# Performance work log

Hardware: AMD Instinct MI355X
Metric: run time of the kernel (lower is better)

The kernel has to match this reference:

```python
"""Hybrid autoregressive decoder trunk with four interleaved token mixers.

Layer i uses token mixer (i mod 4) alone and is followed by a dense squared-ReLU MLP:
  0: chunked spatial-gating MLP (gMLP style, causal 128x128 position mixing per channel group)
  1: short gated convolution (LFM2 style, B * conv3(C * h))
  2: multi-scale causal pooling (PoolFormer style, windows 2/4/8/16 per channel group)
  3: DSA sparse attention (lightning indexer -> top-k -> gathered MLA-style latent MQA attention)
Pre-RMSNorm before every sub-layer, plain residual adds, final RMSNorm. NoPE.

Inputs: x (BATCH, SEQ, D_MODEL) float32 plus per-layer weights (leading dim = number of
layers of that mixer type). Output: (BATCH, SEQ, D_MODEL).
"""
import jax, jax.numpy as jnp
from jax import lax

D_MODEL = 1024
BATCH = 16
SEQ = 4096
DEPTH = 4

N_MIXERS = 4
EPS = 1e-6
D_FF = 4 * D_MODEL

A_CHUNK = 128
A_GROUPS = 8
A_WIDTH = D_MODEL
A_GDIM = A_WIDTH // A_GROUPS

B_WIDTH = D_MODEL
B_KSIZE = 3

C_WINDOWS = (2, 4, 8, 16)
C_GROUPS = len(C_WINDOWS)
C_GDIM = D_MODEL // C_GROUPS

D_HEADS = 16
D_LAT = 128
D_VDIM = D_MODEL // D_HEADS
D_IDX_HEADS = 8
D_IDX_DIM = 64
D_TOPK_MAX = 256
D_QBLOCK = 128
D_SPLITS = (D_HEADS * D_LAT,
            D_HEADS * D_LAT + D_LAT,
            D_HEADS * D_LAT + D_LAT + D_IDX_HEADS * D_IDX_DIM,
            D_HEADS * D_LAT + D_LAT + D_IDX_HEADS * D_IDX_DIM + D_IDX_DIM)
D_IN_COLS = D_SPLITS[-1] + D_IDX_HEADS


def _type_counts():
    return [sum(1 for i in range(DEPTH) if i % N_MIXERS == m) for m in range(N_MIXERS)]


def rmsnorm(x, g):
    xf = x.astype(jnp.float32)
    y = xf * lax.rsqrt(jnp.mean(xf * xf, axis=-1, keepdims=True) + EPS)
    return (y * g.astype(jnp.float32)).astype(x.dtype)


def mixer_chunked_sgu(h, w_in, v_g, w_s, b_s, w_out):
    bsz, L, _ = h.shape
    z = jax.nn.gelu(h @ w_in)
    u, v = jnp.split(z, 2, axis=-1)
    v = rmsnorm(v, v_g)
    n = L // A_CHUNK
    v = v.reshape(bsz, n, A_CHUNK, A_GROUPS, A_GDIM)
    causal = jnp.tril(jnp.ones((A_CHUNK, A_CHUNK), dtype=bool))
    ws = jnp.where(causal[None], w_s, jnp.zeros_like(w_s)).astype(v.dtype)
    s = jnp.einsum('gts,bnsgc->bntgc', ws, v) + b_s.T.astype(v.dtype)[None, None, :, :, None]
    s = s.reshape(bsz, L, A_WIDTH)
    return (u * s) @ w_out


def mixer_short_conv(h, w_in, conv_w, w_out):
    bg, cg, hv = jnp.split(h @ w_in, 3, axis=-1)
    z = cg * hv
    y = lax.conv_general_dilated(z, conv_w.astype(z.dtype), window_strides=(1,),
                                 padding=[(B_KSIZE - 1, 0)],
                                 dimension_numbers=('NWC', 'WIO', 'NWC'),
                                 feature_group_count=B_WIDTH)
    return (bg * y) @ w_out


def mixer_multiscale_pool(h, w_in, w_grp, scale):
    bsz, L, _ = h.shape
    z = h @ w_in
    zf = z.astype(jnp.float32).reshape(bsz, L, C_GROUPS, C_GDIM)
    cs = jnp.cumsum(zf, axis=1)
    cs = jnp.concatenate([jnp.zeros_like(cs[:, :1]), cs], axis=1)
    t = jnp.arange(L)
    pooled = []
    for g, w in enumerate(C_WINDOWS):
        lo = jnp.maximum(t + 1 - w, 0)
        seg = cs[:, 1:, g] - cs[:, lo, g]
        cnt = (t + 1 - lo).astype(jnp.float32)
        pooled.append(seg / cnt[None, :, None])
    pooled = jnp.stack(pooled, axis=2) - zf
    y = jnp.einsum('blgc,gcd->blgd', pooled.astype(z.dtype), w_grp)
    return y.reshape(bsz, L, D_MODEL) * scale


def mixer_dsa(h, w_in, kv_g, w_uv, w_out):
    bsz, L, _ = h.shape
    topk = min(D_TOPK_MAX, L // 4)
    q, c, qi, ki, wi = jnp.split(h @ w_in, list(D_SPLITS), axis=-1)
    q = q.reshape(bsz, L, D_HEADS, D_LAT)
    c = rmsnorm(c, kv_g)
    qi = qi.reshape(bsz, L, D_IDX_HEADS, D_IDX_DIM)
    wi = wi * (D_IDX_HEADS ** -0.5 * D_IDX_DIM ** -0.5)
    n_blk = L // D_QBLOCK
    key_pos = jnp.arange(L)

    def to_blocks(a):
        return a.reshape(bsz, n_blk, D_QBLOCK, *a.shape[2:]).swapaxes(0, 1)

    def block(args):
        qb, qib, wib, blk = args
        qpos = blk * D_QBLOCK + jnp.arange(D_QBLOCK)
        logits = jnp.einsum('bthd,bsd->bths', qib, ki)
        score = jnp.einsum('bths,bth->bts', jax.nn.relu(logits).astype(jnp.float32),
                           wib.astype(jnp.float32))
        causal = key_pos[None, :] <= qpos[:, None]
        score = jnp.where(causal[None], score, -jnp.inf)
        _, idx = lax.top_k(score, topk)
        kv_sel = jax.vmap(lambda cb, ib: cb[ib])(c, idx)
        valid = idx <= qpos[None, :, None]
        att = jnp.einsum('bthd,btkd->bthk', qb, kv_sel).astype(jnp.float32) * (D_LAT ** -0.5)
        att = jnp.where(valid[:, :, None, :], att, -jnp.inf)
        p = jax.nn.softmax(att, axis=-1).astype(c.dtype)
        return jnp.einsum('bthk,btkd->bthd', p, kv_sel)

    o = lax.map(block, (to_blocks(q), to_blocks(qi), to_blocks(wi), jnp.arange(n_blk)))
    o = o.swapaxes(0, 1).reshape(bsz, L, D_HEADS, D_LAT)
    o = jnp.einsum('blhc,hcv->blhv', o, w_uv).reshape(bsz, L, D_HEADS * D_VDIM)
    return o @ w_out


def channel_mlp(h, w1, w2):
    a = jax.nn.relu(h @ w1)
    return (a * a) @ w2


def setup_inputs(seed: int = 0) -> dict:
    key = jax.random.key(seed)
    ks = iter(jax.random.split(key, 32))
    nA, nB, nC, nD = _type_counts()
    f32 = jnp.float32

    def nrm(shape, scale):
        return jax.random.normal(next(ks), shape, f32) * scale

    def gain(shape):
        return 1.0 + 0.02 * jax.random.normal(next(ks), shape, f32)

    return {
        "x": jax.random.normal(next(ks), (BATCH, SEQ, D_MODEL), f32),
        "norm_mix_g": gain((DEPTH, D_MODEL)),
        "norm_mlp_g": gain((DEPTH, D_MODEL)),
        "final_g": gain((D_MODEL,)),
        "a_w_in": nrm((nA, D_MODEL, 2 * A_WIDTH), D_MODEL ** -0.5),
        "a_v_g": gain((nA, A_WIDTH)),
        "a_w_s": nrm((nA, A_GROUPS, A_CHUNK, A_CHUNK), A_CHUNK ** -0.5),
        "a_b_s": gain((nA, A_GROUPS, A_CHUNK)),
        "a_w_out": nrm((nA, A_WIDTH, D_MODEL), A_WIDTH ** -0.5),
        "b_w_in": nrm((nB, D_MODEL, 3 * B_WIDTH), D_MODEL ** -0.5),
        "b_conv_w": nrm((nB, B_KSIZE, 1, B_WIDTH), B_KSIZE ** -0.5),
        "b_w_out": nrm((nB, B_WIDTH, D_MODEL), B_WIDTH ** -0.5),
        "c_w_in": nrm((nC, D_MODEL, D_MODEL), D_MODEL ** -0.5),
        "c_w_grp": nrm((nC, C_GROUPS, C_GDIM, C_GDIM), C_GDIM ** -0.5),
        "c_scale": gain((nC, D_MODEL)),
        "d_w_in": nrm((nD, D_MODEL, D_IN_COLS), D_MODEL ** -0.5),
        "d_kv_g": gain((nD, D_LAT)),
        "d_w_uv": nrm((nD, D_HEADS, D_LAT, D_VDIM), D_LAT ** -0.5),
        "d_w_out": nrm((nD, D_HEADS * D_VDIM, D_MODEL), (D_HEADS * D_VDIM) ** -0.5),
        "mlp_w1": nrm((DEPTH, D_MODEL, D_FF), D_MODEL ** -0.5),
        "mlp_w2": nrm((DEPTH, D_FF, D_MODEL), D_FF ** -0.5),
    }


def reference(x, norm_mix_g, norm_mlp_g, final_g, a_w_in, a_v_g, a_w_s, a_b_s, a_w_out,
              b_w_in, b_conv_w, b_w_out, c_w_in, c_w_grp, c_scale,
              d_w_in, d_kv_g, d_w_uv, d_w_out, mlp_w1, mlp_w2):
    for i in range(DEPTH):
        m, j = i % N_MIXERS, i // N_MIXERS
        h = rmsnorm(x, norm_mix_g[i])
        if m == 0:
            y = mixer_chunked_sgu(h, a_w_in[j], a_v_g[j], a_w_s[j], a_b_s[j], a_w_out[j])
        elif m == 1:
            y = mixer_short_conv(h, b_w_in[j], b_conv_w[j], b_w_out[j])
        elif m == 2:
            y = mixer_multiscale_pool(h, c_w_in[j], c_w_grp[j], c_scale[j])
        else:
            y = mixer_dsa(h, d_w_in[j], d_kv_g[j], d_w_uv[j], d_w_out[j])
        x = x + y
        x = x + channel_mlp(rmsnorm(x, norm_mlp_g[i]), mlp_w1[i], mlp_w2[i])
    return rmsnorm(x, final_g)
```

## Files before the change

### kernel.hip

```cpp
#include <hip/hip_runtime.h>
#include <hip/hip_cooperative_groups.h>
#include <cstdio>
namespace cg = cooperative_groups;

#ifndef PROBE_DUP
#define PROBE_DUP 0
#endif
#ifndef TOPK_HIST
#define TOPK_HIST 1
#endif
#ifndef PROBE_TOPK
#define PROBE_TOPK 0
#endif
#define LAS __attribute__((address_space(3)))
typedef unsigned short bf16_t;
typedef short bf16x8 __attribute__((ext_vector_type(8)));
typedef float f32x4 __attribute__((ext_vector_type(4)));
typedef float f32x2 __attribute__((ext_vector_type(2)));
typedef unsigned u32x4 __attribute__((ext_vector_type(4)));
typedef unsigned u32x2 __attribute__((ext_vector_type(2)));
typedef unsigned short u16x4 __attribute__((ext_vector_type(4)));

constexpr int MTOK = 65536, DM = 1024, SEQ = 4096;
constexpr size_t MiB = 1ull << 20;
constexpr size_t WS_XB = 0;
constexpr size_t WS_BIG = 128 * MiB;
constexpr size_t WS_CN = 640 * MiB;
constexpr size_t WS_IDX = 656 * MiB;
constexpr size_t WS_SS = 800 * MiB;
constexpr size_t WS_BAR = 688 * MiB;
constexpr size_t WS_W = 692 * MiB;
constexpr size_t W_A_IN = WS_W + 0 * MiB, W_A_OUT = WS_W + 4 * MiB, W_A_S = WS_W + 6 * MiB, W_B_IN = WS_W + 7 * MiB, W_B_OUT = WS_W + 13 * MiB,
                 W_C_IN = WS_W + 15 * MiB, W_C_GRP = WS_W + 17 * MiB, W_D_IN = WS_W + 18 * MiB, W_D_COMB = WS_W + 24 * MiB, W_1 = WS_W + 28 * MiB, W_2 = WS_W + 60 * MiB;
constexpr int DSA_LD = 2816;
constexpr int LDS_BYTES = 131072 + 1024 + 8192;
constexpr int NPHASE = 47;

struct Params {
    const float *x, *norm_mix_g, *norm_mlp_g, *final_g, *a_w_in, *a_v_g, *a_w_s, *a_b_s, *a_w_out, *b_w_in, *b_conv_w, *b_w_out, *c_w_in, *c_w_grp, *c_scale,
        *d_w_in, *d_kv_g, *d_w_uv, *d_w_out, *mlp_w1, *mlp_w2;
    float* out; unsigned char* ws; int ph_lo, ph_hi;
};

__device__ __forceinline__ unsigned cvt_pk_bf16(float lo, float hi) { unsigned r; asm volatile("v_cvt_pk_bf16_f32 %0, %1, %2" : "=v"(r) : "v"(lo), "v"(hi)); return r; }
__device__ __forceinline__ int opaque_tid(int wv) { int l; asm volatile("v_mbcnt_lo_u32_b32 %0, -1, 0\n\tv_mbcnt_hi_u32_b32 %0, -1, %0" : "=v"(l)); return wv * 64 + l; }
__device__ __forceinline__ float bflo(unsigned w) { return __uint_as_float(w << 16); }
__device__ __forceinline__ float bfhi(unsigned w) { return __uint_as_float(w & 0xffff0000u); }
__device__ __forceinline__ float wave_sum(float v) {
#pragma unroll
    for (int o = 32; o; o >>= 1) v += __shfl_xor(v, o);
    return v;
}
__device__ __forceinline__ float sum16(const float* p) { const f32x4 a = *(const f32x4*)p, b = *(const f32x4*)(p + 4), c = *(const f32x4*)(p + 8), d = *(const f32x4*)(p + 12);
    return (((a[0] + a[1]) + (a[2] + a[3])) + ((b[0] + b[1]) + (b[2] + b[3]))) + (((c[0] + c[1]) + (c[2] + c[3])) + ((d[0] + d[1]) + (d[2] + d[3]))); }
__device__ __forceinline__ float xrow16_max(float x) {
    auto s = __builtin_amdgcn_permlane16_swap(__float_as_uint(x), __float_as_uint(x), false, false);
    x = fmaxf(__uint_as_float(s[0]), __uint_as_float(s[1]));
    auto t = __builtin_amdgcn_permlane32_swap(__float_as_uint(x), __float_as_uint(x), false, false);
    return fmaxf(__uint_as_float(t[0]), __uint_as_float(t[1]));
}
__device__ __forceinline__ float xrow16_sum(float x) {
    auto s = __builtin_amdgcn_permlane16_swap(__float_as_uint(x), __float_as_uint(x), false, false);
    x = __uint_as_float(s[0]) + __uint_as_float(s[1]);
    auto t = __builtin_amdgcn_permlane32_swap(__float_as_uint(x), __float_as_uint(x), false, false);
    return __uint_as_float(t[0]) + __uint_as_float(t[1]);
}
__device__ __forceinline__ unsigned off_b(unsigned row, unsigned ch) { return 256u * row + 16u * (ch ^ (((row & 3) << 2) | ((row >> 2) & 3))); }
__device__ __forceinline__ bf16x8 tr_read2(unsigned a0, unsigned a1) {
    u16x4 lo, hi;
    asm volatile("ds_read_b64_tr_b16 %0, %2\n\tds_read_b64_tr_b16 %1, %3\n\ts_waitcnt lgkmcnt(0)" : "=&v"(lo), "=&v"(hi) : "v"(a0), "v"(a1) : "memory");
    bf16x8 r; r[0] = (short)lo[0]; r[1] = (short)lo[1]; r[2] = (short)lo[2]; r[3] = (short)lo[3]; r[4] = (short)hi[0]; r[5] = (short)hi[1]; r[6] = (short)hi[2]; r[7] = (short)hi[3];
    return r;
}
__device__ __forceinline__ void tr_read8(const unsigned (&a)[8], bf16x8 (&r)[4]) {
    u16x4 v0, v1, v2, v3, v4, v5, v6, v7;
    asm volatile("ds_read_b64_tr_b16 %0, %8\n\tds_read_b64_tr_b16 %1, %9\n\tds_read_b64_tr_b16 %2, %10\n\tds_read_b64_tr_b16 %3, %11\n\t"
                 "ds_read_b64_tr_b16 %4, %12\n\tds_read_b64_tr_b16 %5, %13\n\tds_read_b64_tr_b16 %6, %14\n\tds_read_b64_tr_b16 %7, %15\n\ts_waitcnt lgkmcnt(0)"
                 : "=&v"(v0), "=&v"(v1), "=&v"(v2), "=&v"(v3), "=&v"(v4), "=&v"(v5), "=&v"(v6), "=&v"(v7)
                 : "v"(a[0]), "v"(a[1]), "v"(a[2]), "v"(a[3]), "v"(a[4]), "v"(a[5]), "v"(a[6]), "v"(a[7]) : "memory");
    const u16x4 lo[4] = {v0, v2, v4, v6}, hi[4] = {v1, v3, v5, v7};
#pragma unroll
    for (int i = 0; i < 4; ++i) { r[i][0] = (short)lo[i][0]; r[i][1] = (short)lo[i][1]; r[i][2] = (short)lo[i][2]; r[i][3] = (short)lo[i][3]; r[i][4] = (short)hi[i][0]; r[i][5] = (short)hi[i][1]; r[i][6] = (short)hi[i][2]; r[i][7] = (short)hi[i][3]; }
}

namespace pg8 {
constexpr int BM = 256, BK = 64, HALF = 128, HTB = HALF * BK * 2, STAGE_BYTES = 8 * HTB, NXCD = 8, WGM = 8;
__device__ __forceinline__ int lds_byte(int r, int c) { const int st = (r >> 4) * 2 + (c >> 5), rr = r & 15, cc = c & 31, ob = rr * 64 + cc * 2; return st * 1024 + (ob ^ (((ob >> 9) & 1) << 5)); }
__device__ __forceinline__ void stage_rc(int b, int& R, int& C) { const int st = b / 1024, sb = b % 1024, swz = sb ^ (((sb >> 9) & 1) << 5); R = (st >> 1) * 16 + swz / 64; C = (st & 1) * 32 + (swz % 64) / 2; }
__device__ __forceinline__ int perm32(int rho) { const int n = rho >> 4, i = rho & 15; return 8 * (i >> 2) + 4 * n + (i & 3); }
struct Unit { int pm, pn; };
struct Gemm { const bf16_t* A; const bf16_t* Bt; int M, N, K, lda, apn; };
struct StaticOrder {
    int nM, nN, nwg, G, c;
    __device__ void init(int M, int N, int G_, int c_) { nM = M / BM; nN = N / BM; nwg = nM * nN; G = G_; c = c_; }
    __device__ bool next(int i, Unit& u) const {
        const long L = (long)i * G + c; if (L >= nwg) return false;
        int wgid = (int)L; { const int q = nwg / NXCD, r = nwg % NXCD, xcd = wgid % NXCD, off = wgid / NXCD; wgid = (xcd < r ? xcd * (q + 1) : r * (q + 1) + (xcd - r) * q) + off; }
        const int nig = WGM * nN, gid = wgid / nig, fm = gid * WGM, gsz = (nM - fm) < WGM ? (nM - fm) : WGM;
        u.pm = fm + ((wgid % nig) % gsz); u.pn = (wgid % nig) / gsz; return true;
    }
};

__device__ __forceinline__ float gelu_tanh(float x) {
    const float y = 0.7978845608f * (x + 0.044715f * x * x * x);
    const float e = __builtin_amdgcn_exp2f(-2.885390082f * y);
    return x * __builtin_amdgcn_rcpf(1.0f + e);
}
struct EpiAct {
    static constexpr bool PERM = true;
    bf16_t* O; int ldc; const float* ss_in; float* ssv; int ACT;
    __device__ __forceinline__ void operator()(const f32x4 (&acc)[2][2][4][2], const Unit& u, int wr, int wc, int fr, int fq) const {
        const int row0 = u.pm * BM + wr * 64 + fr, col0 = u.pn * BM + wc * 32 + 8 * fq;
        float rsv[2][4];
#pragma unroll
        for (int ai = 0; ai < 2; ++ai)
#pragma unroll
            for (int m = 0; m < 4; ++m) {
                const f32x4 pz = *(const f32x4*)(ss_in + (size_t)(row0 + ai * HALF + m * 16) * 16 + 4 * fq);
// ... 145 lines not shown
    PG8_WAIT_V(0);
    if (wr == 0) PG8_BAR;
    PG8_BAR;
#undef PG8_SA
#undef PG8_SB
#undef PG8_STAGE
#undef PG8_LDA
#undef PG8_LDB
#undef PG8_MMA
#undef PG8_WAIT_V
#undef PG8_WAIT_L
#undef PG8_BAR
#undef PG8_SCHED
}
}

__device__ void transpose_convert(int gw, int nw, int lane, const float* W, int K, int N, int Npad, bf16_t* Wt, int ldt, const float* rowgain, const float* colgain) {
    const int kb_n = K / 16, units = kb_n * (Npad / 256);
    for (int u = gw; u < units; u += nw) {
        const int k0 = (u % kb_n) * 16, n = (u / kb_n) * 256 + 4 * lane;
        f32x4 v[16];
        if (n < N) {
#pragma unroll
            for (int i = 0; i < 16; ++i) v[i] = *(const f32x4*)(W + (size_t)(k0 + i) * N + n);
            if (rowgain) {
#pragma unroll
                for (int i = 0; i < 16; ++i) v[i] *= rowgain[k0 + i];
            }
            if (colgain) { const f32x4 cgv = *(const f32x4*)(colgain + n);
#pragma unroll
                for (int i = 0; i < 16; ++i) v[i] *= cgv; }
        } else {
#pragma unroll
            for (int i = 0; i < 16; ++i) v[i] = (f32x4){0.f, 0.f, 0.f, 0.f};
        }
#pragma unroll
        for (int j = 0; j < 4; ++j) {
            u32x4 w0, w1; w0.x = cvt_pk_bf16(v[0][j], v[1][j]); w0.y = cvt_pk_bf16(v[2][j], v[3][j]); w0.z = cvt_pk_bf16(v[4][j], v[5][j]); w0.w = cvt_pk_bf16(v[6][j], v[7][j]);
            w1.x = cvt_pk_bf16(v[8][j], v[9][j]); w1.y = cvt_pk_bf16(v[10][j], v[11][j]); w1.z = cvt_pk_bf16(v[12][j], v[13][j]); w1.w = cvt_pk_bf16(v[14][j], v[15][j]);
            u32x4* dst = (u32x4*)(Wt + (size_t)(n + j) * ldt + k0); dst[0] = w0; dst[1] = w1;
        }
    }
}

__device__ void phase_prologue(const Params& p, LAS unsigned char* lds, int wv) {
    unsigned char* ws = p.ws;
    const int tid = opaque_tid(wv), lane = tid & 63, wave = tid >> 6;
    const int gw = blockIdx.x * 8 + wave, nw = gridDim.x * 8;
    const size_t gtid = (size_t)blockIdx.x * 512 + tid, gsz = (size_t)gridDim.x * 512;
    float* ss = (float*)(ws + WS_SS);
    bf16_t* xb = (bf16_t*)(ws + WS_XB);
    for (int row2 = (blockIdx.x * 8 + wave) * 2; row2 < MTOK; row2 += gridDim.x * 16) {
        f32x4 xv[2][4];
#pragma unroll
        for (int k = 0; k < 2; ++k)
#pragma unroll
            for (int i = 0; i < 4; ++i) xv[k][i] = ((const f32x4*)(p.x + (size_t)(row2 + k) * DM))[lane + 64 * i];
#pragma unroll
        for (int k = 0; k < 2; ++k) { const int row = row2 + k; float sq = 0.f;
#pragma unroll
            for (int i = 0; i < 4; ++i) { const f32x4 v = xv[k][i]; sq += (v[0] * v[0] + v[1] * v[1]) + (v[2] * v[2] + v[3] * v[3]);
                u32x2 w; w.x = cvt_pk_bf16(v[0], v[1]); w.y = cvt_pk_bf16(v[2], v[3]); *(u32x2*)(xb + (size_t)row * DM + (lane + 64 * i) * 4) = w; }
            sq = wave_sum(sq);
            if (lane < 16) ss[(size_t)row * 16 + lane] = lane == 0 ? sq : 0.f; }
    }
    transpose_convert(gw, nw, lane, p.a_w_in, 1024, 2048, 2048, (bf16_t*)(ws + W_A_IN), 1024, p.norm_mix_g + 0 * DM, nullptr);
    transpose_convert(gw, nw, lane, p.a_w_out, 1024, 1024, 1024, (bf16_t*)(ws + W_A_OUT), 1024, nullptr, nullptr);
    transpose_convert(gw, nw, lane, p.b_w_in, 1024, 3072, 3072, (bf16_t*)(ws + W_B_IN), 1024, p.norm_mix_g + 1 * DM, nullptr);
    transpose_convert(gw, nw, lane, p.b_w_out, 1024, 1024, 1024, (bf16_t*)(ws + W_B_OUT), 1024, nullptr, nullptr);
    transpose_convert(gw, nw, lane, p.c_w_in, 1024, 1024, 1024, (bf16_t*)(ws + W_C_IN), 1024, p.norm_mix_g + 2 * DM, nullptr);
    for (int g = 0; g < 4; ++g)
        transpose_convert(gw, nw, lane, p.c_w_grp + (size_t)g * 65536, 256, 256, 256, (bf16_t*)(ws + W_C_GRP) + (size_t)g * 65536, 256, nullptr, p.c_scale + g * 256);
    transpose_convert(gw, nw, lane, p.d_w_in, 1024, 2760, DSA_LD, (bf16_t*)(ws + W_D_IN), 1024, p.norm_mix_g + 3 * DM, nullptr);
    for (int l = 0; l < 4; ++l) {
        transpose_convert(gw, nw, lane, p.mlp_w1 + (size_t)l * 4194304, 1024, 4096, 4096, (bf16_t*)(ws + W_1) + (size_t)l * 4194304, 1024, p.norm_mlp_g + l * DM, nullptr);
        transpose_convert(gw, nw, lane, p.mlp_w2 + (size_t)l * 4194304, 4096, 1024, 1024, (bf16_t*)(ws + W_2) + (size_t)l * 4194304, 4096, nullptr, nullptr);
    }
    { bf16_t* wsm = (bf16_t*)(ws + W_A_S);
      for (size_t i = gtid; i < (size_t)8 * 128 * 128; i += gsz) { const int s = (int)(i & 127), t = (int)((i >> 7) & 127); const float v = (s <= t) ? p.a_w_s[i] : 0.f; wsm[i] = (bf16_t)(cvt_pk_bf16(v, 0.f) & 0xffffu); } }
    { bf16_t* wc = (bf16_t*)(ws + W_D_COMB);
      for (int u = gw; u < 256 * 4; u += nw) {
          const int k0 = (u >> 2) * 8, n = (u & 3) * 256 + 4 * lane, h = k0 >> 7;
          const float* uv = p.d_w_uv + (size_t)k0 * 64; const float* wo = p.d_w_out + (size_t)h * 64 * 1024 + n;
          f32x4 a[8];
#pragma unroll
          for (int i = 0; i < 8; ++i) a[i] = (f32x4){0.f, 0.f, 0.f, 0.f};
#pragma unroll 4
          for (int v = 0; v < 64; ++v) { const f32x4 w4 = *(const f32x4*)(wo + (size_t)v * 1024);
#pragma unroll
              for (int i = 0; i < 8; ++i) a[i] += w4 * uv[i * 64 + v]; }
#pragma unroll
          for (int j = 0; j < 4; ++j) {
              u32x4 w; w.x = cvt_pk_bf16(a[0][j], a[1][j]); w.y = cvt_pk_bf16(a[2][j], a[3][j]); w.z = cvt_pk_bf16(a[4][j], a[5][j]); w.w = cvt_pk_bf16(a[6][j], a[7][j]);
              *(u32x4*)(wc + (size_t)(n + j) * 2048 + k0) = w; } } }
}

__device__ void phase_sgu(const Params& p, LAS unsigned char* lds, int wv) {
    unsigned char* ws = p.ws;
    const int tid = opaque_tid(wv), lane = tid & 63, wave = __builtin_amdgcn_readfirstlane(tid >> 6), g4 = lane >> 4, l15 = lane & 15, q = l15 >> 2, pp = lane & 3;
    const bf16_t* z = (const bf16_t*)(ws + WS_BIG); bf16_t* us = (bf16_t*)(ws + WS_BIG + 256 * MiB);
    const float* ssv = (const float*)(ws + WS_SS) + (size_t)9 * MTOK * 16; const bf16_t* wsm = (const bf16_t*)(ws + W_A_S);
    const unsigned ldsbase = (unsigned)(size_t)(unsigned char*)lds;
    for (int unit = blockIdx.x; unit < 4096; unit += gridDim.x) {
        const int g = unit & 7, chunk = unit >> 3; const size_t row0 = (size_t)chunk * 128;
#pragma unroll
        for (int i = 0; i < 4; ++i) {
            const int e = tid + 512 * i, r = e >> 4, ch = e & 15;
            const u32x4 raw = *(const u32x4*)(z + (row0 + r) * 2048 + 1024 + g * 128 + ch * 8);
            const float rs = rsqrtf(sum16(ssv + (row0 + r) * 16) * (1.0f / 1024.0f) + 1e-6f);
            const f32x4 g0 = *(const f32x4*)(p.a_v_g + g * 128 + ch * 8), g1 = *(const f32x4*)(p.a_v_g + g * 128 + ch * 8 + 4);
            u32x4 o;
            o.x = cvt_pk_bf16(bflo(raw.x) * rs * g0[0], bfhi(raw.x) * rs * g0[1]); o.y = cvt_pk_bf16(bflo(raw.y) * rs * g0[2], bfhi(raw.y) * rs * g0[3]);
            o.z = cvt_pk_bf16(bflo(raw.z) * rs * g1[0], bfhi(raw.z) * rs * g1[1]); o.w = cvt_pk_bf16(bflo(raw.w) * rs * g1[2], bfhi(raw.w) * rs * g1[3]);
            *(LAS u32x4*)(lds + (r >> 5) * 8192 + off_b(r & 31, ch)) = o;
        }
        __syncthreads();
        const int t = 16 * wave + l15, nks = (wave >> 1) + 1;
        const float bias = p.a_b_s[g * 128 + t]; const size_t rowg = row0 + t;
        u32x2 uu8[8];
#pragma unroll
        for (int ct = 0; ct < 8; ++ct) uu8[ct] = *(const u32x2*)(z + rowg * 2048 + g * 128 + 16 * ct + 4 * g4);
        f32x4 acc[8];
#pragma unroll
        for (int ct = 0; ct < 8; ++ct) acc[ct] = (f32x4){0.f, 0.f, 0.f, 0.f};
        for (int ks = 0; ks < nks; ++ks) {
            const bf16x8 Bw = *(const bf16x8*)(wsm + ((size_t)g * 128 + t) * 128 + 32 * ks + 8 * g4);
#pragma unroll
            for (int cb = 0; cb < 2; ++cb) {
                unsigned ad[8]; bf16x8 Av[4];
#pragma unroll
                for (int i = 0; i < 4; ++i) { const int ct = 4 * cb + i;
                    ad[2 * i] = ldsbase + ks * 8192 + off_b(8 * g4 + q, 2 * ct + (pp >> 1)) + 8 * (pp & 1); ad[2 * i + 1] = ldsbase + ks * 8192 + off_b(8 * g4 + 4 + q, 2 * ct + (pp >> 1)) + 8 * (pp & 1); }
                tr_read8(ad, Av);
#pragma unroll
                for (int i = 0; i < 4; ++i) acc[4 * cb + i] = __builtin_amdgcn_mfma_f32_16x16x32_bf16(Av[i], Bw, acc[4 * cb + i], 0, 0, 0);
            }
        }
#pragma unroll
        for (int ct = 0; ct < 8; ++ct) {
            const u32x2 uu = uu8[ct];
            u32x2 o; o.x = cvt_pk_bf16(bflo(uu.x) * (acc[ct][0] + bias), bfhi(uu.x) * (acc[ct][1] + bias)); o.y = cvt_pk_bf16(bflo(uu.y) * (acc[ct][2] + bias), bfhi(uu.y) * (acc[ct][3] + bias));
            *(u32x2*)(us + rowg * 1024 + g * 128 + 16 * ct + 4 * g4) = o;
        }
        __syncthreads();
    }
}

__device__ void phase_conv(const Params& p, int wv) {
    unsigned char* ws = p.ws; const bf16_t* bch = (const bf16_t*)(ws + WS_BIG); bf16_t* gated = (bf16_t*)(ws + WS_BIG + 384 * MiB);
    const size_t gtid = (size_t)blockIdx.x * 512 + opaque_tid(wv), gsz = (size_t)gridDim.x * 512;
    for (size_t it = gtid; it < (size_t)4096 * 128; it += gsz) {
        const int ch = (int)(it & 127) * 8, rb = (int)(it >> 7); const int r0 = rb * 16;
        float w0[8], w1[8], w2[8], zm2[8], zm1[8];
#pragma unroll
        for (int j = 0; j < 8; ++j) { w0[j] = p.b_conv_w[ch + j]; w1[j] = p.b_conv_w[1024 + ch + j]; w2[j] = p.b_conv_w[2048 + ch + j]; zm2[j] = 0.f; zm1[j] = 0.f; }
        const int tpos0 = r0 & (SEQ - 1);
        for (int d = 2; d >= 1; --d) {
            if (tpos0 - d >= 0) {
                const bf16_t* rp = bch + (size_t)(r0 - d) * 3072; const u32x4 c = *(const u32x4*)(rp + 1024 + ch), h = *(const u32x4*)(rp + 2048 + ch);
                float zz[8] = {bflo(c.x) * bflo(h.x), bfhi(c.x) * bfhi(h.x), bflo(c.y) * bflo(h.y), bfhi(c.y) * bfhi(h.y), bflo(c.z) * bflo(h.z), bfhi(c.z) * bfhi(h.z), bflo(c.w) * bflo(h.w), bfhi(c.w) * bfhi(h.w)};
#pragma unroll
                for (int j = 0; j < 8; ++j) { if (d == 2) zm2[j] = zz[j]; else zm1[j] = zz[j]; }
            }
        }
        for (int r4 = r0; r4 < r0 + 16; r4 += 4) {
            u32x4 bq[4], cq[4], hq[4];
#pragma unroll
            for (int k = 0; k < 4; ++k) { const bf16_t* rp = bch + (size_t)(r4 + k) * 3072; bq[k] = *(const u32x4*)(rp + ch); cq[k] = *(const u32x4*)(rp + 1024 + ch); hq[k] = *(const u32x4*)(rp + 2048 + ch); }
#pragma unroll
            for (int k = 0; k < 4; ++k) {
                const u32x4 b = bq[k], c = cq[k], h = hq[k];
                float zz[8] = {bflo(c.x) * bflo(h.x), bfhi(c.x) * bfhi(h.x), bflo(c.y) * bflo(h.y), bfhi(c.y) * bfhi(h.y), bflo(c.z) * bflo(h.z), bfhi(c.z) * bfhi(h.z), bflo(c.w) * bflo(h.w), bfhi(c.w) * bfhi(h.w)};
                float bb[8] = {bflo(b.x), bfhi(b.x), bflo(b.y), bfhi(b.y), bflo(b.z), bfhi(b.z), bflo(b.w), bfhi(b.w)};
                float o[8];
#pragma unroll
                for (int j = 0; j < 8; ++j) { o[j] = bb[j] * (w0[j] * zm2[j] + w1[j] * zm1[j] + w2[j] * zz[j]); zm2[j] = zm1[j]; zm1[j] = zz[j]; }
                u32x4 w; w.x = cvt_pk_bf16(o[0], o[1]); w.y = cvt_pk_bf16(o[2], o[3]); w.z = cvt_pk_bf16(o[4], o[5]); w.w = cvt_pk_bf16(o[6], o[7]);
                *(u32x4*)(gated + (size_t)(r4 + k) * 1024 + ch) = w;
            }
        }
    }
}

__device__ __forceinline__ void ld8(const bf16_t* ptr, float (&f)[8]) {
    const u32x4 v = *(const u32x4*)ptr; f[0] = bflo(v.x); f[1] = bfhi(v.x); f[2] = bflo(v.y); f[3] = bfhi(v.y); f[4] = bflo(v.z); f[5] = bfhi(v.z); f[6] = bflo(v.w); f[7] = bfhi(v.w);
}
__device__ void phase_pool(const Params& p, int wv) {
    unsigned char* ws = p.ws; const bf16_t* z = (const bf16_t*)(ws + WS_BIG); bf16_t* pooled = (bf16_t*)(ws + WS_BIG + 128 * MiB);
    const size_t gtid = (size_t)blockIdx.x * 512 + opaque_tid(wv), gsz = (size_t)gridDim.x * 512;
    for (size_t it = gtid; it < (size_t)2048 * 128; it += gsz) {
        const int lane = (int)(it & 63), wv = (int)(it >> 6), chunk = (wv & 3) * 32 + (lane & 31), rb = (wv >> 2) * 2 + (lane >> 5);
        const int ch = chunk * 8, w = 2 << (ch >> 8), r0 = rb * 32;
        float S[8];
#pragma unroll
        for (int j = 0; j < 8; ++j) S[j] = 0.f;
        const int tpos0 = r0 & (SEQ - 1);
        for (int d = 1; d <= w; ++d) {
            if (tpos0 - d >= 0) { float f[8]; ld8(z + (size_t)(r0 - d) * 1024 + ch, f);
#pragma unroll
                for (int j = 0; j < 8; ++j) S[j] += f[j]; }
        }
        for (int r4 = r0; r4 < r0 + 32; r4 += 4) {
            u32x4 fa[4], oa[4];
#pragma unroll
            for (int k = 0; k < 4; ++k) { const int r = r4 + k; fa[k] = *(const u32x4*)(z + (size_t)r * 1024 + ch);
                const int rr = ((r & (SEQ - 1)) - w >= 0) ? r - w : r; oa[k] = *(const u32x4*)(z + (size_t)rr * 1024 + ch); }
#pragma unroll
            for (int k = 0; k < 4; ++k) {
                const int r = r4 + k, tpos = r & (SEQ - 1);
                float f[8] = {bflo(fa[k].x), bfhi(fa[k].x), bflo(fa[k].y), bfhi(fa[k].y), bflo(fa[k].z), bfhi(fa[k].z), bflo(fa[k].w), bfhi(fa[k].w)};
#pragma unroll
                for (int j = 0; j < 8; ++j) S[j] += f[j];
                if (tpos - w >= 0) { float o[8] = {bflo(oa[k].x), bfhi(oa[k].x), bflo(oa[k].y), bfhi(oa[k].y), bflo(oa[k].z), bfhi(oa[k].z), bflo(oa[k].w), bfhi(oa[k].w)};
#pragma unroll
                    for (int j = 0; j < 8; ++j) S[j] -= o[j]; }
                const int cnt = (tpos + 1 < w) ? tpos + 1 : w; const float inv = 1.0f / (float)cnt;
                u32x4 o; o.x = cvt_pk_bf16(S[0] * inv - f[0], S[1] * inv - f[1]); o.y = cvt_pk_bf16(S[2] * inv - f[2], S[3] * inv - f[3]);
                o.z = cvt_pk_bf16(S[4] * inv - f[4], S[5] * inv - f[5]); o.w = cvt_pk_bf16(S[6] * inv - f[6], S[7] * inv - f[7]);
                *(u32x4*)(pooled + (size_t)r * 1024 + ch) = o;
            }
        }
    }
}

__device__ __forceinline__ int cnt_ge8(const unsigned* v, unsigned cand) {
    unsigned long long m0, m1, m2, m3, m4, m5, m6, m7;
    asm("v_cmp_le_u32_e64 %0, %8, %9\n\tv_cmp_le_u32_e64 %1, %8, %10\n\tv_cmp_le_u32_e64 %2, %8, %11\n\tv_cmp_le_u32_e64 %3, %8, %12\n\t"
        "v_cmp_le_u32_e64 %4, %8, %13\n\tv_cmp_le_u32_e64 %5, %8, %14\n\tv_cmp_le_u32_e64 %6, %8, %15\n\tv_cmp_le_u32_e64 %7, %8, %16"
        : "=&s"(m0), "=&s"(m1), "=&s"(m2), "=&s"(m3), "=&s"(m4), "=&s"(m5), "=&s"(m6), "=&s"(m7)
        : "s"(cand), "v"(v[0]), "v"(v[1]), "v"(v[2]), "v"(v[3]), "v"(v[4]), "v"(v[5]), "v"(v[6]), "v"(v[7]));
    return (__builtin_popcountll(m0) + __builtin_popcountll(m1)) + (__builtin_popcountll(m2) + __builtin_popcountll(m3)) +
           (__builtin_popcountll(m4) + __builtin_popcountll(m5)) + (__builtin_popcountll(m6) + __builtin_popcountll(m7));
}
__device__ __forceinline__ void hist_find(LAS unsigned* hist, int lane, int target, int& bin, int& above) {
    const u32x4 h = *(LAS u32x4*)(hist + 4 * lane);
    const int tot = (int)(h.x + h.y + h.z + h.w);
    int suf = tot;
#pragma unroll
    for (int o = 1; o < 64; o <<= 1) { const int t = __shfl_down(suf, o); if (lane + o < 64) suf += t; }
    const int excl = suf - tot;
    const bool mine = (excl < target) && (suf >= target);
    int b, ab, c = excl;
    if (c + (int)h.w >= target) { b = 3; ab = c; } else { c += (int)h.w;
        if (c + (int)h.z >= target) { b = 2; ab = c; } else { c += (int)h.z;
            if (c + (int)h.y >= target) { b = 1; ab = c; } else { c += (int)h.y; b = 0; ab = c; } } }
    const unsigned long long m = __ballot(mine);
    const int src = m ? (int)__ffsll((long long)m) - 1 : 0;
    bin = __builtin_amdgcn_readlane(4 * lane + b, src); above = __builtin_amdgcn_readlane(ab, src);
}
__device__ void phase_topk(const Params& p, LAS unsigned char* lds, int wv) {
    unsigned char* ws = p.ws;
    const int tid = opaque_tid(wv), lane = tid & 63, wave = __builtin_amdgcn_readfirstlane(tid >> 6), g4 = lane >> 4, l15 = lane & 15;
    const bf16_t* din = (const bf16_t*)(ws + WS_BIG); bf16_t* cn = (bf16_t*)(ws + WS_CN); unsigned short* idx = (unsigned short*)(ws + WS_IDX);
    LAS unsigned short* S16 = (LAS unsigned short*)lds;
    constexpr int SROW = 4112;
    { const float kg0 = p.d_kv_g[2 * lane], kg1 = p.d_kv_g[2 * lane + 1];
      for (int row4 = (blockIdx.x * 8 + wave) * 4; row4 < MTOK; row4 += gridDim.x * 32) {
        unsigned raw[4];
#pragma unroll
        for (int j = 0; j < 4; ++j) raw[j] = *(const unsigned*)(din + (size_t)(row4 + j) * DSA_LD + 2048 + 2 * lane);
#pragma unroll
        for (int j = 0; j < 4; ++j) { const float a = bflo(raw[j]), b = bfhi(raw[j]);
            const float sq = wave_sum(a * a + b * b); const float rs = rsqrtf(sq * (1.0f / 128.0f) + 1e-6f);
            *(unsigned*)(cn + (size_t)(row4 + j) * 128 + 2 * lane) = cvt_pk_bf16(a * rs * kg0, b * rs * kg1); }
      } }
    for (int unit = blockIdx.x; unit < 4096; unit += gridDim.x) {
        const bool tiled = (4096 % (2 * (int)gridDim.x)) == 0;
        const int pi = tiled ? (unit / (2 * (int)gridDim.x)) * (int)gridDim.x + (unit % (int)gridDim.x) : (unit >> 1), hi = tiled ? (unit / (int)gridDim.x) & 1 : (unit & 1);
        const int b = pi >> 7, cc = pi & 127, qt = hi ? 255 - cc : cc, qpos0 = qt * 16; const size_t rowq0 = (size_t)b * SEQ + qpos0;
        bf16x8 Aq[8][2]; float wv[8][4];
#pragma unroll
        for (int pr = 0; pr < 8; ++pr) {
            const int qg = pr >> 1, hh = pr & 1;
            const bf16_t* base = din + (rowq0 + 4 * qg + (l15 >> 2)) * DSA_LD + 2176 + (4 * hh + (l15 & 3)) * 64;
            Aq[pr][0] = *(const bf16x8*)(base + 8 * g4); Aq[pr][1] = *(const bf16x8*)(base + 32 + 8 * g4);
            const u32x2 wr = *(const u32x2*)(din + (rowq0 + 4 * qg + g4) * DSA_LD + 2752 + 4 * hh);
            wv[pr][0] = bflo(wr.x) * 0.04419417382f; wv[pr][1] = bfhi(wr.x) * 0.04419417382f; wv[pr][2] = bflo(wr.y) * 0.04419417382f; wv[pr][3] = bfhi(wr.y) * 0.04419417382f;
        }
        const int nkt = (qpos0 + 15) / 16 + 1;
        {
        bf16x8 B0[4], B1[4], N0[4], N1[4];
#pragma unroll
        for (int j = 0; j < 4; ++j) { const int kt = (wave + 8 * j < nkt) ? wave + 8 * j : 0;
            const bf16_t* kb = din + ((size_t)b * SEQ + 16 * kt + l15) * DSA_LD + 2688;
            B0[j] = *(const bf16x8*)(kb + 8 * g4); B1[j] = *(const bf16x8*)(kb + 32 + 8 * g4); }
        for (int kt0 = wave; kt0 < nkt; kt0 += 32) {
#pragma unroll
            for (int j = 0; j < 4; ++j) { const int kt = (kt0 + 32 + 8 * j < nkt) ? kt0 + 32 + 8 * j : 0;
                const bf16_t* kb = din + ((size_t)b * SEQ + 16 * kt + l15) * DSA_LD + 2688;
                N0[j] = *(const bf16x8*)(kb + 8 * g4); N1[j] = *(const bf16x8*)(kb + 32 + 8 * g4); }
#pragma unroll
            for (int j = 0; j < 4; ++j) {
                const int kt = kt0 + 8 * j;
                if (kt < nkt) {
#pragma unroll
                    for (int qg = 0; qg < 4; ++qg) {
                        float part = 0.f;
#pragma unroll
                        for (int hh = 0; hh < 2; ++hh) {
                            const int pr = 2 * qg + hh;
                            f32x4 c = (f32x4){0.f, 0.f, 0.f, 0.f};
                            c = __builtin_amdgcn_mfma_f32_16x16x32_bf16(Aq[pr][0], B0[j], c, 0, 0, 0);
                            c = __builtin_amdgcn_mfma_f32_16x16x32_bf16(Aq[pr][1], B1[j], c, 0, 0, 0);
                            part += (fmaxf(c[0], 0.f) * wv[pr][0] + fmaxf(c[1], 0.f) * wv[pr][1]) + (fmaxf(c[2], 0.f) * wv[pr][2] + fmaxf(c[3], 0.f) * wv[pr][3]);
                        }
                        const _Float16 hsc = (_Float16)(part + 0.0f);
                        S16[(4 * qg + g4) * SROW + 16 * kt + l15] = __builtin_bit_cast(unsigned short, hsc);
                    }
                }
            }
#pragma unroll
            for (int j = 0; j < 4; ++j) { B0[j] = N0[j]; B1[j] = N1[j]; }
        }
        }
        __syncthreads();
        for (int qi2 = 0; qi2 < 2; ++qi2) {
            const int ql = wave + 8 * qi2;
            const int qpos = qpos0 + ql, n = qpos + 1; unsigned short* out = idx + (rowq0 + ql) * 256;
            int lk = lane; asm volatile("" : "+v"(lk));
            if (n <= 256) {
#pragma unroll
                for (int i = 0; i < 4; ++i) { const int j = lane + 64 * i; out[j] = (unsigned short)(j < n ? j : 0xFFFF); }
            } else {
                unsigned u[64];
                const int ni = (n + 63) >> 6;
#pragma unroll
                for (int blk = 0; blk < 8; ++blk) {
                    if (blk * 8 < ni) {
#pragma unroll
                        for (int i = blk * 8; i < blk * 8 + 8; ++i) { const int key = lk + 64 * i; unsigned bits = S16[ql * SROW + key]; bits ^= (bits & 0x8000u) ? 0xFFFFu : 0x8000u; u[i] = key < n ? bits : 0u; }
                    } else {
#pragma unroll
                        for (int i = blk * 8; i < blk * 8 + 8; ++i) u[i] = 0u;
                    }
                }
#if TOPK_HIST
                LAS unsigned* hist = (LAS unsigned*)(lds + 131600 + wave * 1024);
                int b1, above1, b2, above2;
                *(LAS u32x4*)(hist + 4 * lane) = (u32x4){0u, 0u, 0u, 0u};
#pragma unroll
                for (int blk = 0; blk < 8; ++blk) {
                    if (blk * 8 < ni) {
#pragma unroll
                        for (int i = blk * 8; i < blk * 8 + 8; ++i) (void)__hip_atomic_fetch_add(hist + (u[i] >> 8), 1u, __ATOMIC_RELAXED, __HIP_MEMORY_SCOPE_WORKGROUP);
                    }
                }
                hist_find(hist, lane, 256, b1, above1);
                *(LAS u32x4*)(hist + 4 * lane) = (u32x4){0u, 0u, 0u, 0u};
#pragma unroll
                for (int blk = 0; blk < 8; ++blk) {
                    if (blk * 8 < ni) {
#pragma unroll
                        for (int i = blk * 8; i < blk * 8 + 8; ++i) { if ((int)(u[i] >> 8) == b1) (void)__hip_atomic_fetch_add(hist + (u[i] & 255u), 1u, __ATOMIC_RELAXED, __HIP_MEMORY_SCOPE_WORKGROUP); }
                    }
                }
                hist_find(hist, lane, 256 - above1, b2, above2);
                const unsigned T = ((unsigned)b1 << 8) | (unsigned)b2;
                const int G = above1 + above2;
#else
                unsigned T = 0u;
                for (int bit = 15; bit >= 0; --bit) {
                    const unsigned cand = __builtin_amdgcn_readfirstlane(T | (1u << bit)); int cnt = 0;
#pragma unroll
                    for (int blk = 0; blk < 8; ++blk) {
                        if (blk * 8 < ni) cnt += cnt_ge8(&u[blk * 8], cand);
                    }
                    if (cnt >= 256) T = cand;
                }
                int G = 0;
#pragma unroll
                for (int i = 0; i < 64; ++i) G += __popcll(__ballot(u[i] > T));
#endif
                const int need = 256 - G; int base = 0, tie_seen = 0;
                const unsigned long long ltmask = (1ull << lane) - 1ull;
#pragma unroll
                for (int blk = 0; blk < 8; ++blk) {
                    if (blk * 8 < ni) {
#pragma unroll
                        for (int i = blk * 8; i < blk * 8 + 8; ++i) {
                            const bool gt = u[i] > T, eq = u[i] == T;
                            const unsigned long long meq = __ballot(eq);
                            const bool sel = gt || (eq && (tie_seen + __popcll(meq & ltmask)) < need);
                            const unsigned long long msel = __ballot(sel);
                            if (sel) out[base + __popcll(msel & ltmask)] = (unsigned short)(lk + 64 * i);
                            base += __popcll(msel); tie_seen += __popcll(meq);
                        }
                    }
                }
            }
        }
        __syncthreads();
    }
}

__device__ void phase_attn(const Params& p, LAS unsigned char* lds, bool dry, int wv) {
    unsigned char* ws = p.ws;
    const int tid = opaque_tid(wv), lane = tid & 63, wave = __builtin_amdgcn_readfirstlane(tid >> 6), g4 = lane >> 4, l15 = lane & 15, q = l15 >> 2, pp = lane & 3;
    bf16_t* din = (bf16_t*)(ws + WS_BIG); const bf16_t* cn = (const bf16_t*)(ws + WS_CN); const unsigned short* idx = (const unsigned short*)(ws + WS_IDX);
    LAS unsigned char* wl = lds + wave * 8192; const unsigned wbase = (unsigned)(size_t)(unsigned char*)lds + wave * 8192;
    const float scale = 0.08838834764f;
    for (int Q = blockIdx.x * 8 + wave; Q < MTOK; Q += gridDim.x * 8) {
        const int b = Q >> 12, qpos = Q & (SEQ - 1); const int nvalid = qpos + 1 < 256 ? qpos + 1 : 256;
        bf16_t* qrow = din + (size_t)Q * DSA_LD;
        bf16x8 Bq[4];
#pragma unroll
        for (int s = 0; s < 4; ++s) Bq[s] = *(const bf16x8*)(qrow + l15 * 128 + 32 * s + 8 * g4);
        f32x4 O[8];
#pragma unroll
        for (int mt = 0; mt < 8; ++mt) O[mt] = (f32x4){0.f, 0.f, 0.f, 0.f};
        float mrun = -1e30f, lrun = 0.f;
        unsigned kid[16];
#pragma unroll
        for (int i = 0; i < 16; ++i) { const int slot = i * 16 + l15; const unsigned v = idx[(size_t)Q * 256 + slot]; kid[i] = slot < nvalid ? v : 0u; }
        bf16x8 A[2][4], An[2][4];
#pragma unroll
        for (int tl = 0; tl < 2; ++tl) { const bf16_t* crow = cn + ((size_t)b * SEQ + kid[tl]) * 128;
#pragma unroll
            for (int s = 0; s < 4; ++s) A[tl][s] = *(const bf16x8*)(crow + 32 * s + 8 * g4); }
#pragma unroll
        for (int ck = 0; ck < 8; ++ck) {
            if (ck * 32 < nvalid) {
                if (ck < 7) {
#pragma unroll
                    for (int tl = 0; tl < 2; ++tl) { const bf16_t* crow = cn + ((size_t)b * SEQ + kid[(ck < 7 ? ck + 1 : ck) * 2 + tl]) * 128;
#pragma unroll
                        for (int s = 0; s < 4; ++s) An[tl][s] = *(const bf16x8*)(crow + 32 * s + 8 * g4); }
                }
                f32x4 S0 = (f32x4){0.f, 0.f, 0.f, 0.f}, S1 = (f32x4){0.f, 0.f, 0.f, 0.f};
#pragma unroll
                for (int s = 0; s < 4; ++s) { S0 = __builtin_amdgcn_mfma_f32_16x16x32_bf16(A[0][s], Bq[s], S0, 0, 0, 0); S1 = __builtin_amdgcn_mfma_f32_16x16x32_bf16(A[1][s], Bq[s], S1, 0, 0, 0); }
#pragma unroll
                for (int tl = 0; tl < 2; ++tl)
#pragma unroll
                    for (int s = 0; s < 4; ++s) *(LAS bf16x8*)(wl + off_b(16 * tl + l15, 4 * s + g4)) = A[tl][s];
                float sv[8];
#pragma unroll
                for (int j = 0; j < 4; ++j) { const int s0 = ck * 32 + 4 * g4 + j; sv[j] = s0 < nvalid ? S0[j] * scale : -1e30f; sv[4 + j] = (s0 + 16) < nvalid ? S1[j] * scale : -1e30f; }
                float cm = fmaxf(fmaxf(fmaxf(sv[0], sv[1]), fmaxf(sv[2], sv[3])), fmaxf(fmaxf(sv[4], sv[5]), fmaxf(sv[6], sv[7])));
                cm = xrow16_max(cm);
                const float mn = fmaxf(mrun, cm), alpha = __expf(mrun - mn);
                float pv[8], ps = 0.f;
#pragma unroll
                for (int j = 0; j < 8; ++j) { pv[j] = __expf(sv[j] - mn); ps += pv[j]; }
                lrun = lrun * alpha + ps; mrun = mn;
#pragma unroll
                for (int mt = 0; mt < 8; ++mt) O[mt] *= alpha;
                union { u32x4 u; bf16x8 h; } Pb;
                Pb.u.x = cvt_pk_bf16(pv[0], pv[1]); Pb.u.y = cvt_pk_bf16(pv[2], pv[3]); Pb.u.z = cvt_pk_bf16(pv[4], pv[5]); Pb.u.w = cvt_pk_bf16(pv[6], pv[7]);
                asm volatile("s_waitcnt lgkmcnt(0)" ::: "memory");
#pragma unroll
                for (int mb = 0; mb < 2; ++mb) {
                    unsigned ad[8]; bf16x8 Av[4];
#pragma unroll
                    for (int i = 0; i < 4; ++i) { const int mt = 4 * mb + i;
                        ad[2 * i] = wbase + off_b(4 * g4 + q, 2 * mt + (pp >> 1)) + 8 * (pp & 1); ad[2 * i + 1] = wbase + off_b(16 + 4 * g4 + q, 2 * mt + (pp >> 1)) + 8 * (pp & 1); }
                    tr_read8(ad, Av);
#pragma unroll
                    for (int i = 0; i < 4; ++i) O[4 * mb + i] = __builtin_amdgcn_mfma_f32_16x16x32_bf16(Av[i], Pb.h, O[4 * mb + i], 0, 0, 0);
                }
                if (ck < 7) {
#pragma unroll
                    for (int tl = 0; tl < 2; ++tl)
#pragma unroll
                        for (int s = 0; s < 4; ++s) A[tl][s] = An[tl][s];
                }
            }
        }
        lrun = xrow16_sum(lrun);
        const float inv = 1.0f / lrun;
#pragma unroll
        for (int mt = 0; mt < 8; ++mt) {
// ... 191 lines not shown
```

Baseline: 8.754 ms.

## Prefetch SGU inputs, stream top-k keys from LDS, DPP suffix scan

In the spatial-gating phase, the next unit's v-half rows and sum-of-squares are prefetched into registers while the current unit computes, and the causal weight fragments are loaded before the MFMA loop. The top-k selection now re-reads keys from LDS in each pass instead of holding 64 keys in registers, and writes selected indices to an LDS staging row before one vectorized global store. The histogram suffix scan uses DPP row shifts plus readlanes instead of shuffles, and the weight-combine preprocessing broadcasts uv values via readlane. These target global load latency, register pressure and scattered global writes, at the cost of more live registers in SGU and extra LDS traffic and footprint.

```diff
diff --git a/kernel.hip b/kernel.hip
--- a/kernel.hip
+++ b/kernel.hip
@@ -33,7 +33,7 @@
 constexpr size_t W_A_IN = WS_W + 0 * MiB, W_A_OUT = WS_W + 4 * MiB, W_A_S = WS_W + 6 * MiB, W_B_IN = WS_W + 7 * MiB, W_B_OUT = WS_W + 13 * MiB,
                  W_C_IN = WS_W + 15 * MiB, W_C_GRP = WS_W + 17 * MiB, W_D_IN = WS_W + 18 * MiB, W_D_COMB = WS_W + 24 * MiB, W_1 = WS_W + 28 * MiB, W_2 = WS_W + 60 * MiB;
 constexpr int DSA_LD = 2816;
-constexpr int LDS_BYTES = 131072 + 1024 + 8192;
+constexpr int LDS_BYTES = 131072 + 1024 + 8192 + 4096;
 constexpr int NPHASE = 47;
 
 struct Params {
@@ -345,13 +345,13 @@
       for (int u = gw; u < 256 * 4; u += nw) {
           const int k0 = (u >> 2) * 8, n = (u & 3) * 256 + 4 * lane, h = k0 >> 7;
           const float* uv = p.d_w_uv + (size_t)k0 * 64; const float* wo = p.d_w_out + (size_t)h * 64 * 1024 + n;
-          f32x4 a[8];
-#pragma unroll
-          for (int i = 0; i < 8; ++i) a[i] = (f32x4){0.f, 0.f, 0.f, 0.f};
-#pragma unroll 4
+          f32x4 a[8]; float uvr[8];
+#pragma unroll
+          for (int i = 0; i < 8; ++i) { a[i] = (f32x4){0.f, 0.f, 0.f, 0.f}; uvr[i] = uv[i * 64 + lane]; }
+#pragma unroll 8
           for (int v = 0; v < 64; ++v) { const f32x4 w4 = *(const f32x4*)(wo + (size_t)v * 1024);
 #pragma unroll
-              for (int i = 0; i < 8; ++i) a[i] += w4 * uv[i * 64 + v]; }
+              for (int i = 0; i < 8; ++i) a[i] += w4 * __uint_as_float(__builtin_amdgcn_readlane(__float_as_uint(uvr[i]), v)); }
 #pragma unroll
           for (int j = 0; j < 4; ++j) {
               u32x4 w; w.x = cvt_pk_bf16(a[0][j], a[1][j]); w.y = cvt_pk_bf16(a[2][j], a[3][j]); w.z = cvt_pk_bf16(a[4][j], a[5][j]); w.w = cvt_pk_bf16(a[6][j], a[7][j]);
@@ -364,39 +364,53 @@
     const bf16_t* z = (const bf16_t*)(ws + WS_BIG); bf16_t* us = (bf16_t*)(ws + WS_BIG + 256 * MiB);
     const float* ssv = (const float*)(ws + WS_SS) + (size_t)9 * MTOK * 16; const bf16_t* wsm = (const bf16_t*)(ws + W_A_S);
     const unsigned ldsbase = (unsigned)(size_t)(unsigned char*)lds;
+    u32x4 raw[4]; float ssum[4];
+    if ((int)blockIdx.x < 4096) { const int g = blockIdx.x & 7; const size_t row0 = (size_t)(blockIdx.x >> 3) * 128;
+#pragma unroll
+        for (int i = 0; i < 4; ++i) { const int e = tid + 512 * i, r = e >> 4, ch = e & 15;
+            raw[i] = *(const u32x4*)(z + (row0 + r) * 2048 + 1024 + g * 128 + ch * 8); ssum[i] = sum16(ssv + (row0 + r) * 16); } }
     for (int unit = blockIdx.x; unit < 4096; unit += gridDim.x) {
         const int g = unit & 7, chunk = unit >> 3; const size_t row0 = (size_t)chunk * 128;
 #pragma unroll
         for (int i = 0; i < 4; ++i) {
             const int e = tid + 512 * i, r = e >> 4, ch = e & 15;
-            const u32x4 raw = *(const u32x4*)(z + (row0 + r) * 2048 + 1024 + g * 128 + ch * 8);
-            const float rs = rsqrtf(sum16(ssv + (row0 + r) * 16) * (1.0f / 1024.0f) + 1e-6f);
+            const float rs = rsqrtf(ssum[i] * (1.0f / 1024.0f) + 1e-6f);
             const f32x4 g0 = *(const f32x4*)(p.a_v_g + g * 128 + ch * 8), g1 = *(const f32x4*)(p.a_v_g + g * 128 + ch * 8 + 4);
             u32x4 o;
-            o.x = cvt_pk_bf16(bflo(raw.x) * rs * g0[0], bfhi(raw.x) * rs * g0[1]); o.y = cvt_pk_bf16(bflo(raw.y) * rs * g0[2], bfhi(raw.y) * rs * g0[3]);
-            o.z = cvt_pk_bf16(bflo(raw.z) * rs * g1[0], bfhi(raw.z) * rs * g1[1]); o.w = cvt_pk_bf16(bflo(raw.w) * rs * g1[2], bfhi(raw.w) * rs * g1[3]);
+            o.x = cvt_pk_bf16(bflo(raw[i].x) * rs * g0[0], bfhi(raw[i].x) * rs * g0[1]); o.y = cvt_pk_bf16(bflo(raw[i].y) * rs * g0[2], bfhi(raw[i].y) * rs * g0[3]);
+            o.z = cvt_pk_bf16(bflo(raw[i].z) * rs * g1[0], bfhi(raw[i].z) * rs * g1[1]); o.w = cvt_pk_bf16(bflo(raw[i].w) * rs * g1[2], bfhi(raw[i].w) * rs * g1[3]);
             *(LAS u32x4*)(lds + (r >> 5) * 8192 + off_b(r & 31, ch)) = o;
         }
         __syncthreads();
         const int t = 16 * wave + l15, nks = (wave >> 1) + 1;
         const float bias = p.a_b_s[g * 128 + t]; const size_t rowg = row0 + t;
-        u32x2 uu8[8];
+        u32x2 uu8[8]; bf16x8 Bw4[4];
+#pragma unroll
+        for (int ks = 0; ks < 4; ++ks) Bw4[ks] = *(const bf16x8*)(wsm + ((size_t)g * 128 + t) * 128 + 32 * (ks < nks ? ks : 0) + 8 * g4);
 #pragma unroll
         for (int ct = 0; ct < 8; ++ct) uu8[ct] = *(const u32x2*)(z + rowg * 2048 + g * 128 + 16 * ct + 4 * g4);
+        { const int nu = unit + (int)gridDim.x;
+          if (nu < 4096) { const int g2 = nu & 7; const size_t r2 = (size_t)(nu >> 3) * 128;
+#pragma unroll
+              for (int i = 0; i < 4; ++i) { const int e = tid + 512 * i, r = e >> 4, ch = e & 15;
+                  raw[i] = *(const u32x4*)(z + (r2 + r) * 2048 + 1024 + g2 * 128 + ch * 8); ssum[i] = sum16(ssv + (r2 + r) * 16); } } }
         f32x4 acc[8];
 #pragma unroll
         for (int ct = 0; ct < 8; ++ct) acc[ct] = (f32x4){0.f, 0.f, 0.f, 0.f};
-        for (int ks = 0; ks < nks; ++ks) {
-            const bf16x8 Bw = *(const bf16x8*)(wsm + ((size_t)g * 128 + t) * 128 + 32 * ks + 8 * g4);
-#pragma unroll
-            for (int cb = 0; cb < 2; ++cb) {
-                unsigned ad[8]; bf16x8 Av[4];
-#pragma unroll
-                for (int i = 0; i < 4; ++i) { const int ct = 4 * cb + i;
-                    ad[2 * i] = ldsbase + ks * 8192 + off_b(8 * g4 + q, 2 * ct + (pp >> 1)) + 8 * (pp & 1); ad[2 * i + 1] = ldsbase + ks * 8192 + off_b(8 * g4 + 4 + q, 2 * ct + (pp >> 1)) + 8 * (pp & 1); }
-                tr_read8(ad, Av);
-#pragma unroll
-                for (int i = 0; i < 4; ++i) acc[4 * cb + i] = __builtin_amdgcn_mfma_f32_16x16x32_bf16(Av[i], Bw, acc[4 * cb + i], 0, 0, 0);
+#pragma unroll
+        for (int ks = 0; ks < 4; ++ks) {
+            if (ks < nks) {
+                const bf16x8 Bw = Bw4[ks];
+#pragma unroll
+                for (int cb = 0; cb < 2; ++cb) {
+                    unsigned ad[8]; bf16x8 Av[4];
+#pragma unroll
+                    for (int i = 0; i < 4; ++i) { const int ct = 4 * cb + i;
+                        ad[2 * i] = ldsbase + ks * 8192 + off_b(8 * g4 + q, 2 * ct + (pp >> 1)) + 8 * (pp & 1); ad[2 * i + 1] = ldsbase + ks * 8192 + off_b(8 * g4 + 4 + q, 2 * ct + (pp >> 1)) + 8 * (pp & 1); }
+                    tr_read8(ad, Av);
+#pragma unroll
+                    for (int i = 0; i < 4; ++i) acc[4 * cb + i] = __builtin_amdgcn_mfma_f32_16x16x32_bf16(Av[i], Bw, acc[4 * cb + i], 0, 0, 0);
+                }
             }
         }
 #pragma unroll
@@ -499,8 +513,12 @@
     const u32x4 h = *(LAS u32x4*)(hist + 4 * lane);
     const int tot = (int)(h.x + h.y + h.z + h.w);
     int suf = tot;
-#pragma unroll
-    for (int o = 1; o < 64; o <<= 1) { const int t = __shfl_down(suf, o); if (lane + o < 64) suf += t; }
+    suf += __builtin_amdgcn_update_dpp(0, suf, 0x101, 0xf, 0xf, true);
+    suf += __builtin_amdgcn_update_dpp(0, suf, 0x102, 0xf, 0xf, true);
+    suf += __builtin_amdgcn_update_dpp(0, suf, 0x104, 0xf, 0xf, true);
+    suf += __builtin_amdgcn_update_dpp(0, suf, 0x108, 0xf, 0xf, true);
+    { const int r1 = __builtin_amdgcn_readlane(suf, 16), r2 = __builtin_amdgcn_readlane(suf, 32), r3 = __builtin_amdgcn_readlane(suf, 48); const int g = lane >> 4;
+      suf += (g == 0) ? (r1 + r2 + r3) : (g == 1) ? (r2 + r3) : (g == 2) ? r3 : 0; }
     const int excl = suf - tot;
     const bool mine = (excl < target) && (suf >= target);
     int b, ab, c = excl;
@@ -585,71 +603,42 @@
 #pragma unroll
                 for (int i = 0; i < 4; ++i) { const int j = lane + 64 * i; out[j] = (unsigned short)(j < n ? j : 0xFFFF); }
             } else {
-                unsigned u[64];
-                const int ni = (n + 63) >> 6;
-#pragma unroll
-                for (int blk = 0; blk < 8; ++blk) {
-                    if (blk * 8 < ni) {
-#pragma unroll
-                        for (int i = blk * 8; i < blk * 8 + 8; ++i) { const int key = lk + 64 * i; unsigned bits = S16[ql * SROW + key]; bits ^= (bits & 0x8000u) ? 0xFFFFu : 0x8000u; u[i] = key < n ? bits : 0u; }
-                    } else {
-#pragma unroll
-                        for (int i = blk * 8; i < blk * 8 + 8; ++i) u[i] = 0u;
-                    }
-                }
-#if TOPK_HIST
+                const int ni4 = (((n + 63) >> 6) + 3) & ~3;
+                const LAS unsigned short* srow = S16 + ql * SROW;
                 LAS unsigned* hist = (LAS unsigned*)(lds + 131600 + wave * 1024);
+                LAS unsigned short* orow = (LAS unsigned short*)(lds + 139792 + wave * 512);
+#define TOPK_KEY(i_) ({ const int key_ = lk + 64 * (i_); unsigned b_ = srow[key_]; b_ ^= (b_ & 0x8000u) ? 0xFFFFu : 0x8000u; (key_ < n) ? b_ : 0u; })
                 int b1, above1, b2, above2;
                 *(LAS u32x4*)(hist + 4 * lane) = (u32x4){0u, 0u, 0u, 0u};
-#pragma unroll
-                for (int blk = 0; blk < 8; ++blk) {
-                    if (blk * 8 < ni) {
-#pragma unroll
-                        for (int i = blk * 8; i < blk * 8 + 8; ++i) (void)__hip_atomic_fetch_add(hist + (u[i] >> 8), 1u, __ATOMIC_RELAXED, __HIP_MEMORY_SCOPE_WORKGROUP);
-                    }
+                for (int i0 = 0; i0 < ni4; i0 += 4) {
+#pragma unroll
+                    for (int j = 0; j < 4; ++j) { const unsigned uk = TOPK_KEY(i0 + j); (void)__hip_atomic_fetch_add(hist + (uk >> 8), 1u, __ATOMIC_RELAXED, __HIP_MEMORY_SCOPE_WORKGROUP); }
                 }
                 hist_find(hist, lane, 256, b1, above1);
                 *(LAS u32x4*)(hist + 4 * lane) = (u32x4){0u, 0u, 0u, 0u};
-#pragma unroll
-                for (int blk = 0; blk < 8; ++blk) {
-                    if (blk * 8 < ni) {
-#pragma unroll
-                        for (int i = blk * 8; i < blk * 8 + 8; ++i) { if ((int)(u[i] >> 8) == b1) (void)__hip_atomic_fetch_add(hist + (u[i] & 255u), 1u, __ATOMIC_RELAXED, __HIP_MEMORY_SCOPE_WORKGROUP); }
-                    }
+                for (int i0 = 0; i0 < ni4; i0 += 4) {
+#pragma unroll
+                    for (int j = 0; j < 4; ++j) { const unsigned uk = TOPK_KEY(i0 + j); if ((int)(uk >> 8) == b1) (void)__hip_atomic_fetch_add(hist + (uk & 255u), 1u, __ATOMIC_RELAXED, __HIP_MEMORY_SCOPE_WORKGROUP); }
                 }
                 hist_find(hist, lane, 256 - above1, b2, above2);
                 const unsigned T = ((unsigned)b1 << 8) | (unsigned)b2;
                 const int G = above1 + above2;
-#else
-                unsigned T = 0u;
-                for (int bit = 15; bit >= 0; --bit) {
-                    const unsigned cand = __builtin_amdgcn_readfirstlane(T | (1u << bit)); int cnt = 0;
-#pragma unroll
-                    for (int blk = 0; blk < 8; ++blk) {
-                        if (blk * 8 < ni) cnt += cnt_ge8(&u[blk * 8], cand);
-                    }
-                    if (cnt >= 256) T = cand;
-                }
-                int G = 0;
-#pragma unroll
-                for (int i = 0; i < 64; ++i) G += __popcll(__ballot(u[i] > T));
-#endif
                 const int need = 256 - G; int base = 0, tie_seen = 0;
                 const unsigned long long ltmask = (1ull << lane) - 1ull;
-#pragma unroll
-                for (int blk = 0; blk < 8; ++blk) {
-                    if (blk * 8 < ni) {
-#pragma unroll
-                        for (int i = blk * 8; i < blk * 8 + 8; ++i) {
-                            const bool gt = u[i] > T, eq = u[i] == T;
-                            const unsigned long long meq = __ballot(eq);
-                            const bool sel = gt || (eq && (tie_seen + __popcll(meq & ltmask)) < need);
-                            const unsigned long long msel = __ballot(sel);
-                            if (sel) out[base + __popcll(msel & ltmask)] = (unsigned short)(lk + 64 * i);
-                            base += __popcll(msel); tie_seen += __popcll(meq);
-                        }
+                for (int i0 = 0; i0 < ni4; i0 += 4) {
+#pragma unroll
+                    for (int j = 0; j < 4; ++j) {
+                        const unsigned uk = TOPK_KEY(i0 + j);
+                        const bool gt = uk > T, eq = uk == T;
+                        const unsigned long long meq = __ballot(eq);
+                        const bool sel = gt || (eq && (tie_seen + __popcll(meq & ltmask)) < need);
+                        const unsigned long long msel = __ballot(sel);
+                        if (sel) orow[base + __popcll(msel & ltmask)] = (unsigned short)(lk + 64 * (i0 + j));
+                        base += __popcll(msel); tie_seen += __popcll(meq);
                     }
                 }
+#undef TOPK_KEY
+                *(u32x2*)(out + 4 * lane) = *(LAS u32x2*)(orow + 4 * lane);
             }
         }
         __syncthreads();
```

Result: no change. 8.740 ms (-0.2%).
